# Kernel tuning notes

Measured on AMD Instinct MI355X. Metric: run time of the kernel, lower is better.

## Reference

```python
import math
import jax, jax.numpy as jnp
from jax import lax
import numpy as np

D_MODEL = 1024
BATCH = 8
SEQ = 8192
DEPTH = 1

GRID_W = 64
CTX_LEN = 256
DA_HEADS = 8
DA_DH = 64
DA_DV = 2 * DA_DH
Q_BLOCK = 128
GLA_HEADS = 4
GLA_DK = D_MODEL // (2 * GLA_HEADS)
GLA_DV = D_MODEL // GLA_HEADS
GLA_GATE_RANK = 16
GLA_GATE_NORM = 16.0
GLA_CHUNK = 64
D_FF = 4 * D_MODEL
ROPE_THETA = 10000.0
ROPE_AXIS_DIM = DA_DH // 2
N_BRANCH = 2
N_MOD = 6
EPS = 1e-6
IN_WIDTHS = (DA_HEADS * 2 * DA_DH,
             DA_HEADS * 2 * DA_DH,
             DA_HEADS * DA_DV,
             GLA_HEADS * GLA_DK,
             GLA_HEADS * GLA_DK,
             GLA_HEADS * GLA_DV,
             2 * GLA_GATE_RANK,
             GLA_HEADS * GLA_DV,
             N_BRANCH * D_MODEL)
D_IN = sum(IN_WIDTHS)


def rms_norm(x, gain):
    xf = x.astype(jnp.float32)
    y = xf * lax.rsqrt(jnp.mean(xf * xf, axis=-1, keepdims=True) + EPS)
    return (y * gain.astype(jnp.float32)).astype(x.dtype)


def modulate(x, shift, scale):
    return x * (1.0 + scale) + shift


def axial_angles(T):
    rows = T // GRID_W
    r, col = jnp.meshgrid(jnp.arange(rows), jnp.arange(GRID_W), indexing='ij')
    inv = ROPE_THETA ** (-jnp.arange(0, ROPE_AXIS_DIM, 2, dtype=jnp.float32) / ROPE_AXIS_DIM)
    ang_r = r.reshape(-1, 1).astype(jnp.float32) * inv
    ang_c = col.reshape(-1, 1).astype(jnp.float32) * inv
    return ang_r, ang_c


def rotate_half_pairs(x, ang):
    cos = jnp.cos(ang)[:, None, None, :].astype(x.dtype)
    sin = jnp.sin(ang)[:, None, None, :].astype(x.dtype)
    x1, x2 = jnp.split(x, 2, axis=-1)
    return jnp.concatenate([x1 * cos - x2 * sin, x2 * cos + x1 * sin], axis=-1)


def axial_rope(x, ang_r, ang_c):
    return jnp.concatenate([rotate_half_pairs(x[..., :ROPE_AXIS_DIM], ang_r),
                            rotate_half_pairs(x[..., ROPE_AXIS_DIM:], ang_c)], axis=-1)


def diff_attend(q, k, v, lam):
    B, Tq = q.shape[:2]
    nblk = Tq // Q_BLOCK
    qb = q.reshape(B, nblk, Q_BLOCK, DA_HEADS, 2, DA_DH).swapaxes(0, 1)
    scale = DA_DH ** -0.5

    def block(qi):
        s = jnp.einsum('bqhcd,bkhcd->bhcqk', qi, k).astype(jnp.float32) * scale
        p = jax.nn.softmax(s, axis=-1)
        p = p[:, :, 0] - lam * p[:, :, 1]
        return jnp.einsum('bhqk,bkhe->bqhe', p.astype(v.dtype), v)

    o = lax.map(block, qb)
    return o.swapaxes(0, 1).reshape(B, Tq, DA_HEADS, DA_DV)


def gla_chunk_scan(q, k, v, g, state):
    B, H, T, _ = q.shape
    dv = v.shape[-1]
    n = T // GLA_CHUNK

    def chunks(a):
        return jnp.moveaxis(a.astype(jnp.float32).reshape(B, H, n, GLA_CHUNK, a.shape[-1]), 2, 0)

    tri = jnp.tril(jnp.ones((GLA_CHUNK, GLA_CHUNK), dtype=bool))[:, :, None]

    def step(S, inp):
        qc, kc, vc, gc = inp
        b = jnp.cumsum(gc, axis=2)
        o_inter = jnp.einsum('bhik,bhkv->bhiv', qc * jnp.exp(b), S)
        diff = b[:, :, :, None, :] - b[:, :, None, :, :]
        decay = jnp.where(tri, jnp.exp(jnp.where(tri, diff, 0.0)), 0.0)
        A = jnp.einsum('bhik,bhjk,bhijk->bhij', qc, kc, decay)
        o_intra = jnp.einsum('bhij,bhjv->bhiv', A, vc)
        b_last = b[:, :, -1:]
        S = jnp.exp(b_last)[:, :, 0, :, None] * S + jnp.einsum(
            'bhjk,bhjv->bhkv', kc * jnp.exp(b_last - b), vc)
        return S, o_inter + o_intra

    S, o = lax.scan(step, state.astype(jnp.float32), (chunks(q), chunks(k), chunks(v), chunks(g)))
    return jnp.moveaxis(o, 0, 2).reshape(B, H, T, dv), S


def gla_final_state(k, v, g):
    b = jnp.cumsum(g.astype(jnp.float32), axis=2)
    w = jnp.exp(b[:, :, -1:] - b)
    return jnp.einsum('bhtk,bhtv->bhkv', k.astype(jnp.float32) * w, v.astype(jnp.float32))


def flip_t(a):
    return jnp.flip(a, axis=2)


def gla_bidir(q, k, v, g_f, g_b, S_f, S_b):
    o_f, _ = gla_chunk_scan(q, k, v, g_f, S_f)
    o_b, _ = gla_chunk_scan(flip_t(q), flip_t(k), flip_t(v), flip_t(g_b), S_b)
    return o_f + flip_t(o_b)


def project(h, w_in, w_gate_up, b_gate_up):
    B, T = h.shape[:2]
    parts = jnp.split(h @ w_in, np.cumsum(IN_WIDTHS)[:-1].tolist(), axis=-1)
    da_q, da_k, da_v, gq, gk, gv, g_low, g_out, merge = parts
    da_q = da_q.reshape(B, T, DA_HEADS, 2, DA_DH)
    da_k = da_k.reshape(B, T, DA_HEADS, 2, DA_DH)
    da_v = da_v.reshape(B, T, DA_HEADS, DA_DV)

    def heads(a, d):
        return a.reshape(B, T, GLA_HEADS, d).transpose(0, 2, 1, 3)

    gq = heads(gq, GLA_DK) * (GLA_DK ** -0.5)
    gk = heads(gk, GLA_DK)
    gv = heads(gv, GLA_DV)
    gate = jnp.einsum('btzr,zrk->btzk', g_low.reshape(B, T, 2, GLA_GATE_RANK), w_gate_up) + b_gate_up
    gate = jax.nn.log_sigmoid(gate.astype(jnp.float32)) / GLA_GATE_NORM
    g_f = heads(gate[:, :, 0], GLA_DK)
    g_b = heads(gate[:, :, 1], GLA_DK)
    return da_q, da_k, da_v, gq, gk, gv, g_f, g_b, g_out, merge


def finish_and_merge(o_da, o_gla, g_out, merge, p, lam_init):
    B, T = o_da.shape[:2]
    y_da = (rms_norm(o_da, p['da_head_norm']) * (1.0 - lam_init)).reshape(B, T, DA_HEADS * DA_DV)
    o_gla = jnp.swapaxes(o_gla, 1, 2).astype(g_out.dtype)
    y_gla = (rms_norm(o_gla, p['gla_head_norm'])
             * jax.nn.silu(g_out.reshape(B, T, GLA_HEADS, GLA_DV))).reshape(B, T, GLA_HEADS * GLA_DV)
    gates = jax.nn.sigmoid(merge).reshape(B, T, N_BRANCH, D_MODEL)
    y = gates[:, :, 0] * (y_da @ p['w_branch_da']) + gates[:, :, 1] * (y_gla @ p['w_branch_gla'])
    return y @ p['w_out']


def sq_relu_mlp(h, w_ff1, w_ff2):
    return jnp.square(jax.nn.relu(h @ w_ff1)) @ w_ff2


def trunk_layer(x, ctx, mod_lat, mod_ctx, p, layer_idx, update_ctx):
    T = x.shape[1]
    lam_init = 0.8 - 0.6 * math.exp(-0.3 * layer_idx)
    f32 = jnp.float32
    lam = (jnp.exp(jnp.sum(p['lambda_q1'].astype(f32) * p['lambda_k1'].astype(f32)))
           - jnp.exp(jnp.sum(p['lambda_q2'].astype(f32) * p['lambda_k2'].astype(f32))) + lam_init)
    sh1, sc1, gt1, sh2, sc2, gt2 = jnp.split(mod_lat, N_MOD, axis=-1)
    csh1, csc1, cgt1, csh2, csc2, cgt2 = jnp.split(mod_ctx, N_MOD, axis=-1)

    h = modulate(rms_norm(x, p['pre_norm1']), sh1, sc1)
    hc = modulate(rms_norm(ctx, p['pre_norm1']), csh1, csc1)
    da_q, da_k, da_v, gq, gk, gv, g_f, g_b, g_out, merge = project(h, p['w_in'], p['w_gate_up'], p['b_gate_up'])
    cda_q, cda_k, cda_v, cgq, cgk, cgv, cg_f, cg_b, cg_out, cmerge = project(hc, p['w_in'], p['w_gate_up'], p['b_gate_up'])

    ang_r, ang_c = axial_angles(T)
    q_lat = axial_rope(da_q, ang_r, ang_c)
    k_lat = axial_rope(da_k, ang_r, ang_c)
    k_all = jnp.concatenate([k_lat, cda_k], axis=1)
    v_all = jnp.concatenate([da_v, cda_v], axis=1)
    o_da = diff_attend(q_lat, k_all, v_all, lam)

    S_f = gla_final_state(cgk, cgv, cg_f)
    S_b = gla_final_state(flip_t(cgk), flip_t(cgv), flip_t(cg_b))
    o_gla = gla_bidir(gq, gk, gv, g_f, g_b, S_f, S_b)

    y = finish_and_merge(o_da, o_gla, g_out, merge, p, lam_init)
    x_new = x + gt1 * rms_norm(y, p['post_norm1'])

    h2 = modulate(rms_norm(x_new, p['pre_norm2']), sh2, sc2)
    x_new = x_new + gt2 * rms_norm(sq_relu_mlp(h2, p['w_ff1'], p['w_ff2']), p['post_norm2'])

    if update_ctx:
        o_da_c = diff_attend(cda_q, cda_k, cda_v, lam)
        zero_state = jnp.zeros_like(S_f)
        o_gla_c = gla_bidir(cgq, cgk, cgv, cg_f, cg_b, zero_state, zero_state)
        yc = finish_and_merge(o_da_c, o_gla_c, cg_out, cmerge, p, lam_init)
        ctx = ctx + cgt1 * rms_norm(yc, p['post_norm1'])
        hc2 = modulate(rms_norm(ctx, p['pre_norm2']), csh2, csc2)
        ctx = ctx + cgt2 * rms_norm(sq_relu_mlp(hc2, p['w_ff1'], p['w_ff2']), p['post_norm2'])
    return x_new, ctx


def setup_inputs(seed: int = 0) -> dict:
    key = jax.random.key(seed)
    ks = jax.random.split(key, 26)
    D = D_MODEL
    nrm = jax.random.normal
    f32 = jnp.float32

    def gain(k, d):
        return 1.0 + 0.05 * nrm(k, (DEPTH, d), f32)

    return {
        'x': nrm(ks[0], (BATCH, SEQ, D), f32),
        'c': nrm(ks[1], (BATCH, D), f32),
        'ctx': nrm(ks[2], (BATCH, CTX_LEN, D), f32),
        'c_ctx': nrm(ks[3], (D,), f32),
        'w_mod': nrm(ks[4], (DEPTH, D, N_MOD * D), f32) * (0.5 * D ** -0.5),
        'b_mod': 0.01 * nrm(ks[5], (DEPTH, N_MOD * D), f32),
        'pre_norm1': gain(ks[6], D),
        'w_in': nrm(ks[7], (DEPTH, D, D_IN), f32) * D ** -0.5,
        'w_gate_up': nrm(ks[8], (DEPTH, 2, GLA_GATE_RANK, GLA_HEADS * GLA_DK), f32) * GLA_GATE_RANK ** -0.5,
        'b_gate_up': 0.1 * nrm(ks[9], (DEPTH, 2, GLA_HEADS * GLA_DK), f32),
        'lambda_q1': 0.1 * nrm(ks[10], (DEPTH, DA_DH), f32),
        'lambda_k1': 0.1 * nrm(ks[11], (DEPTH, DA_DH), f32),
        'lambda_q2': 0.1 * nrm(ks[12], (DEPTH, DA_DH), f32),
        'lambda_k2': 0.1 * nrm(ks[13], (DEPTH, DA_DH), f32),
        'da_head_norm': gain(ks[14], DA_DV),
        'gla_head_norm': gain(ks[15], GLA_DV),
        'w_branch_da': nrm(ks[16], (DEPTH, DA_HEADS * DA_DV, D), f32) * (DA_HEADS * DA_DV) ** -0.5,
        'w_branch_gla': nrm(ks[17], (DEPTH, GLA_HEADS * GLA_DV, D), f32) * (GLA_HEADS * GLA_DV) ** -0.5,
        'w_out': nrm(ks[18], (DEPTH, D, D), f32) * D ** -0.5,
        'post_norm1': gain(ks[19], D),
        'pre_norm2': gain(ks[20], D),
        'w_ff1': nrm(ks[21], (DEPTH, D, D_FF), f32) * D ** -0.5,
        'w_ff2': nrm(ks[22], (DEPTH, D_FF, D), f32) * D_FF ** -0.5,
        'post_norm2': gain(ks[23], D),
    }


def reference(x, c, ctx, c_ctx, w_mod, b_mod, pre_norm1, w_in, w_gate_up, b_gate_up,
              lambda_q1, lambda_k1, lambda_q2, lambda_k2, da_head_norm, gla_head_norm,
              w_branch_da, w_branch_gla, w_out, post_norm1, pre_norm2, w_ff1, w_ff2, post_norm2):
    for layer in range(DEPTH):
        mod_lat = (jax.nn.silu(c) @ w_mod[layer] + b_mod[layer])[:, None, :]
        mod_ctx = (jax.nn.silu(c_ctx) @ w_mod[layer] + b_mod[layer])[None, None, :]
        p = {
            'pre_norm1': pre_norm1[layer], 'w_in': w_in[layer],
            'w_gate_up': w_gate_up[layer], 'b_gate_up': b_gate_up[layer],
            'lambda_q1': lambda_q1[layer], 'lambda_k1': lambda_k1[layer],
            'lambda_q2': lambda_q2[layer], 'lambda_k2': lambda_k2[layer],
            'da_head_norm': da_head_norm[layer], 'gla_head_norm': gla_head_norm[layer],
            'w_branch_da': w_branch_da[layer], 'w_branch_gla': w_branch_gla[layer],
            'w_out': w_out[layer], 'post_norm1': post_norm1[layer],
            'pre_norm2': pre_norm2[layer], 'w_ff1': w_ff1[layer], 'w_ff2': w_ff2[layer],
            'post_norm2': post_norm2[layer],
        }
        x, ctx = trunk_layer(x, ctx, mod_lat, mod_ctx, p, layer, layer + 1 < DEPTH)
    return x
```

## Files before the change

kernel.hip:

```cpp
#include <hip/hip_runtime.h>
#include <hip/hip_cooperative_groups.h>
#include <cstdio>
namespace cg = cooperative_groups;

typedef unsigned short bf16_t;
typedef short bf16x8 __attribute__((ext_vector_type(8)));
typedef float f32x16 __attribute__((ext_vector_type(16)));
typedef float f32x4 __attribute__((ext_vector_type(4)));
typedef float f32x2 __attribute__((ext_vector_type(2)));
typedef __bf16 bf2_t __attribute__((ext_vector_type(2)));
typedef _Float16 h4_t __attribute__((ext_vector_type(4)));

#define DI __device__ __forceinline__
#define MFMA32(a, b, c) __builtin_amdgcn_mfma_f32_32x32x16_bf16((a), (b), (c), 0, 0, 0)

constexpr int NT = 512;
constexpr int TLAT = 8192, NB = 8, NLAT = 65536, NROW = 67584, TKV = 8448;
constexpr float EPS = 1e-6f;
constexpr size_t MiB = 1048576;
constexpr size_t OFF_WIN = 0;
constexpr size_t OFF_WDA = OFF_WIN + 8448ull * 1024 * 2;
constexpr size_t OFF_WGLA = OFF_WDA + 2 * MiB;
constexpr size_t OFF_WOUT = OFF_WGLA + 2 * MiB;
constexpr size_t OFF_WFF1 = OFF_WOUT + 2 * MiB;
// ... 18 lines not shown
constexpr size_t R_BB = R_Q + 66 * MiB;
constexpr size_t R_OF = R_K + 4 * MiB;
constexpr size_t R_OB = R_VT;
constexpr size_t R_YGLA = R_SG;
constexpr size_t R_Y = R_GVT;
constexpr size_t R_Y2 = R_SG;
constexpr size_t R_H2 = R_H;
constexpr size_t R_U = R_Q;
constexpr size_t R_Y3 = R_GVT;

struct Params {
    const float *x, *c, *ctx, *c_ctx, *w_mod, *b_mod, *pre_norm1, *w_in, *w_gate_up, *b_gate_up;
    const float *lq1, *lk1, *lq2, *lk2, *da_hn, *gla_hn, *w_bda, *w_bgla, *w_out, *post_norm1, *pre_norm2, *w_ff1, *w_ff2, *post_norm2;
    float* out;
    char* ws;
};

DI unsigned pk2(float a, float b) { f32x2 v = {a, b}; bf2_t r = __builtin_convertvector(v, bf2_t); return __builtin_bit_cast(unsigned, r); }
DI bf16_t bf1(float a) { __bf16 r = (__bf16)a; return __builtin_bit_cast(unsigned short, r); }
DI float bflo(unsigned v) { return __uint_as_float(v << 16); }
DI float bfhi(unsigned v) { return __uint_as_float(v & 0xffff0000u); }
DI float wave_sum(float v) {
#pragma unroll
    for (int o = 32; o >= 1; o >>= 1) v += __shfl_xor(v, o);
    return v;
}
DI int get_tid() { int t = threadIdx.x; asm volatile("" : "+v"(t)); return t; }
DI float sigmoidf_(float x) { return __builtin_amdgcn_rcpf(1.0f + __expf(-x)); }

template <int MODE>
DI void repack(const float* __restrict__ src, int K, int Nsrc, bf16_t* __restrict__ dst, int Nd, long gtid, long gsz) {
    const long total = (long)Nd * (K / 8);
    for (long it = gtid; it < total; it += gsz) {
        const int n = (int)(it % Nd), kc = (int)(it / Nd);
        int col = n; bool valid = true;
        if (MODE == 1) { if (n < 5120) col = n; else if (n < 8192) col = n + 32; else if (n < 8224) col = n - 8192 + 5120; else valid = false; }
        float v[8];
#pragma unroll
        for (int j = 0; j < 8; ++j) v[j] = valid ? src[(size_t)(kc * 8 + j) * Nsrc + col] : 0.f;
        uint4 o; o.x = pk2(v[0], v[1]); o.y = pk2(v[2], v[3]); o.z = pk2(v[4], v[5]); o.w = pk2(v[6], v[7]);
        *(uint4*)(dst + (size_t)n * K + kc * 8) = o;
    }
}

DI void sincos_acc(float a, float& s, float& c) {
    const float q = rintf(a * 0.63661977236758134f);
    float r = fmaf(-q, 1.5703125f, a); r = fmaf(-q, 4.837512969970703125e-4f, r); r = fmaf(-q, 7.54978995489188216e-8f, r);
    const float r2 = r * r;
    const float sp = r + r * r2 * (-1.6666666666e-1f + r2 * (8.3333333333e-3f + r2 * (-1.98412698e-4f + r2 * 2.7557319e-6f)));
    const float cp = 1.0f + r2 * (-0.5f + r2 * (4.16666666667e-2f + r2 * (-1.38888888889e-3f + r2 * (2.48015873e-5f + r2 * -2.75573192e-7f))));
    const int qi = ((int)q) & 3;
    s = (qi == 0) ? sp : (qi == 1) ? cp : (qi == 2) ? -sp : -cp;
    c = (qi == 0) ? cp : (qi == 1) ? -sp : (qi == 2) ? -cp : sp;
}

DI void phase_prep(const Params& p, char* smem) {
    const int tid = get_tid();
    const long gsz = (long)gridDim.x * NT, gtid = (long)blockIdx.x * NT + tid;
    char* ws = p.ws;
    repack<1>(p.w_in, 1024, 8224, (bf16_t*)(ws + OFF_WIN), 8448, gtid, gsz);
    repack<0>(p.w_bda, 1024, 1024, (bf16_t*)(ws + OFF_WDA), 1024, gtid, gsz);
    if (gtid < 256) ((float*)(ws + OFF_KMAX))[gtid] = 0.f;
    if (gtid < 2048) {
        const int pos = (int)gtid >> 4, f = (int)gtid & 15;
        const float inv = exp2f(-(float)f * (13.287712379549449f / 16.0f));
        float s, c; sincos_acc((float)pos * inv, s, c);
        float* rt = (float*)(ws + OFF_ROPE);
        rt[gtid] = c; rt[2048 + gtid] = s;
    }
    float* sil = (float*)smem;
    float* modp = (float*)(ws + OFF_MODP);
    for (int item = blockIdx.x; item < 192; item += gridDim.x) {
        const int cb = item % 12, ks = item / 12;
        __syncthreads();
        for (int i = tid; i < 9 * 64; i += NT) {
            const int r = i >> 6, kk = i & 63;
            const float v = (r < 8) ? p.c[r * 1024 + ks * 64 + kk] : p.c_ctx[ks * 64 + kk];
            sil[i] = v * sigmoidf_(v);
        }
        __syncthreads();
        const int n = cb * 512 + tid;
        float acc[9];
#pragma unroll
        for (int r = 0; r < 9; ++r) acc[r] = 0.f;
        for (int kk = 0; kk < 64; ++kk) {
            const float w = p.w_mod[(size_t)(ks * 64 + kk) * 6144 + n];
#pragma unroll
            for (int r = 0; r < 9; ++r) acc[r] = fmaf(sil[r * 64 + kk], w, acc[r]);
        }
#pragma unroll
        for (int r = 0; r < 9; ++r) modp[(size_t)(ks * 9 + r) * 6144 + n] = acc[r];
    }
}

DI void load_mod(const Params& p, int r, int which, float* dst) {
    const float* modp = (const float*)(p.ws + OFF_MODP);
    for (int n = threadIdx.x; n < 1024; n += NT) {
        float a = p.b_mod[which * 1024 + n];
#pragma unroll
        for (int ks = 0; ks < 16; ++ks) a += modp[(size_t)(ks * 9 + r) * 6144 + which * 1024 + n];
        dst[n] = a;
    }
}

DI void h_row2(const Params& p, const float* md, bf16_t* H, int rowA, int rowB, int lane) {
    const float* sa = rowA < NLAT ? p.x + (size_t)rowA * 1024 : p.ctx + (size_t)(rowA - NLAT) * 1024;
    const float* sbp = rowB < NLAT ? p.x + (size_t)rowB * 1024 : p.ctx + (size_t)(rowB - NLAT) * 1024;
    f32x4 va[4], vb[4]; float sa2 = 0.f, sb2 = 0.f;
#pragma unroll
    for (int j = 0; j < 4; ++j) { va[j] = *(const f32x4*)(sa + lane * 4 + 256 * j); vb[j] = *(const f32x4*)(sbp + lane * 4 + 256 * j); }
#pragma unroll
    for (int j = 0; j < 4; ++j) {
        sa2 += va[j].x * va[j].x + va[j].y * va[j].y + va[j].z * va[j].z + va[j].w * va[j].w;
        sb2 += vb[j].x * vb[j].x + vb[j].y * vb[j].y + vb[j].z * vb[j].z + vb[j].w * vb[j].w;
    }
    sa2 = wave_sum(sa2); sb2 = wave_sum(sb2);
    const float ra = rsqrtf(sa2 * (1.0f / 1024.0f) + EPS), rb = rsqrtf(sb2 * (1.0f / 1024.0f) + EPS);
#pragma unroll
    for (int j = 0; j < 4; ++j) {
        const int col = lane * 4 + 256 * j;
        const f32x4 g = *(const f32x4*)(p.pre_norm1 + col);
        const f32x4 sh = *(const f32x4*)(md + col), sc = *(const f32x4*)(md + 1024 + col);
        float oa[4], ob[4];
#pragma unroll
        for (int e = 0; e < 4; ++e) { const float gm = g[e] * (1.f + sc[e]); oa[e] = va[j][e] * ra * gm + sh[e]; ob[e] = vb[j][e] * rb * gm + sh[e]; }
        uint2 o; o.x = pk2(oa[0], oa[1]); o.y = pk2(oa[2], oa[3]);
        *(uint2*)(H + (size_t)rowA * 1024 + col) = o;
        o.x = pk2(ob[0], ob[1]); o.y = pk2(ob[2], ob[3]);
        *(uint2*)(H + (size_t)rowB * 1024 + col) = o;
    }
}

DI void phase_h(const Params& p, char* smem) {
    float* md = (float*)smem;
    const int tid = get_tid(), lane = tid & 63, w = tid >> 6;
    bf16_t* H = (bf16_t*)(p.ws + R_H);
    for (int tile = blockIdx.x; tile < 256; tile += gridDim.x) {
        __syncthreads();
        load_mod(p, tile >> 5, 0, md); load_mod(p, tile >> 5, 1, md + 1024);
        __syncthreads();
        for (int i = 0; i < 16; ++i) h_row2(p, md, H, tile * 256 + w * 32 + i, tile * 256 + w * 32 + 16 + i, lane);
    }
    __syncthreads();
    load_mod(p, 8, 0, md); load_mod(p, 8, 1, md + 1024);
    __syncthreads();
    for (int r2 = blockIdx.x * 8 + w; r2 < 1024; r2 += gridDim.x * 8) h_row2(p, md, H, NLAT + 2 * r2, NLAT + 2 * r2 + 1, lane);
}

typedef __attribute__((address_space(3))) unsigned lds_u32;
DI lds_u32* to_lds(const void* p) { return (lds_u32*)(unsigned)(size_t)p; }
#define GLDS16(src, dst) __builtin_amdgcn_global_load_lds((const unsigned*)(src), to_lds(dst), 16, 0, 0)

#define MFMA16(a, b, c) __builtin_amdgcn_mfma_f32_16x16x32_bf16((a), (b), (c), 0, 0, 0)
template <bool SWAP, class Epi>
DI void gemm_tile(const bf16_t* A, int lda, const bf16_t* B, int ldb, int K, int m0, int n0, bool first, bool has_next, int nm0, int nn0, char* smem, Epi& epi) {
    const int tid = get_tid(), lane = tid & 63, w = tid >> 6, wm = w >> 2, wn = w & 3, l15 = lane & 15, q = lane >> 4;
    f32x4 acc[8][4];
#pragma unroll
    for (int i = 0; i < 8; ++i)
#pragma unroll
        for (int j = 0; j < 4; ++j) acc[i][j] = (f32x4){0.f, 0.f, 0.f, 0.f};
    const int srow = 8 * w + (lane >> 3), schunk = (lane & 7) ^ (4 * (w & 1) + (lane >> 4));
    const bf16_t* ga = A + (size_t)(m0 + srow) * lda + schunk * 8;
    const bf16_t* gb = B + (size_t)(n0 + srow) * ldb + schunk * 8;
    const bf16_t* nga = A + (size_t)(nm0 + srow) * lda + schunk * 8;
    const bf16_t* ngb = B + (size_t)(nn0 + srow) * ldb + schunk * 8;
    const int sw = (l15 >> 1) & 7;
    const int aofs = (128 * wm + l15) * 128, bofs = 32768 + (64 * wn + l15) * 128;
    char* sdst = smem + w * 1024;
#define GEMM_STAGE(pa, pb, buf, kt_) do { _Pragma("unroll") for (int i = 0; i < 4; ++i) { \
        GLDS16(pa + (size_t)i * 64 * lda + (kt_) * 64, sdst + (buf) * 65536 + i * 8192); \
        GLDS16(pb + (size_t)i * 64 * ldb + (kt_) * 64, sdst + (buf) * 65536 + 32768 + i * 8192); } } while (0)
    if (first) {
        GEMM_STAGE(ga, gb, 0, 0);
        asm volatile("s_waitcnt vmcnt(0)" ::: "memory");
        __syncthreads();
    }
    const int KT = K >> 6;
    for (int kt = 0; kt < KT; ++kt) {
        const int cur = kt & 1;
        if (kt + 1 < KT) GEMM_STAGE(ga, gb, cur ^ 1, kt + 1);
        else if (has_next) GEMM_STAGE(nga, ngb, cur ^ 1, 0);
        const char* sb = smem + cur * 65536;
#pragma unroll
        for (int kk = 0; kk < 2; ++kk) {
            const int co = ((4 * kk + q) ^ sw) << 4;
            bf16x8 af[8], bf[4];
#pragma unroll
            for (int mi = 0; mi < 8; ++mi) af[mi] = *(const bf16x8*)(sb + aofs + mi * 2048 + co);
#pragma unroll
            for (int ni = 0; ni < 4; ++ni) bf[ni] = *(const bf16x8*)(sb + bofs + ni * 2048 + co);
#pragma unroll
            for (int mi = 0; mi < 8; ++mi)
#pragma unroll
                for (int ni = 0; ni < 4; ++ni) acc[mi][ni] = SWAP ? MFMA16(af[mi], bf[ni], acc[mi][ni]) : MFMA16(bf[ni], af[mi], acc[mi][ni]);
        }
        asm volatile("s_waitcnt vmcnt(0)" ::: "memory");
        __syncthreads();
    }
#undef GEMM_STAGE
#pragma unroll
    for (int mi = 0; mi < 8; ++mi) {
        if constexpr (SWAP) {
#pragma unroll
            for (int ni = 0; ni < 4; ++ni) epi.vt(m0 + 128 * wm + 16 * mi + 4 * q, n0 + 64 * wn + 16 * ni + l15, acc[mi][ni]);
        } else epi(m0 + 128 * wm + 16 * mi + l15, n0 + 64 * wn, acc[mi], q);
        asm volatile("" ::: "memory");
    }
}

DI void tile_map(int id, int MT, int NTl, int& mt, int& nt) {
    const int x = id & 7, local = id >> 3, mtx = MT >> 3;
    const int full = mtx >> 2, per = 4 * NTl;
    int patch = local / per, wv = local - patch * per, pm = 4;
    if (patch >= full) { patch = full; wv = local - full * per; pm = mtx - full * 4; }
    const int mo = wv % pm; nt = wv / pm;
    mt = (patch * 4 + mo) * 8 + x;
}

DI void tile_map_in(int id, int& mt, int& nt) {
    if (id < 8448) { tile_map(id, 256, 33, mt, nt); return; }
    const int id2 = id - 8448, k = id2 >> 3;
    mt = 256 + (id2 & 7);
    nt = k < 8 ? 4 + k : k < 10 ? 14 + (k - 8) : k < 14 ? 16 + (k - 10) : 32;
}
template <bool VSWAP, class Epi>
DI void gemm_phase_ex(const bf16_t* A, int lda, const bf16_t* B, int ldb, int K, int MT, int NTl, char* smem, Epi& epi, int bid, int nblk) {
    const int total = VSWAP ? 8448 + 120 : MT * NTl;
    bool first = true;
    for (int id = bid; id < total; id += nblk) {
        int mt, nt, mt2 = 0, nt2 = 0;
        if (VSWAP) tile_map_in(id, mt, nt); else tile_map(id, MT, NTl, mt, nt);
        const bool has_next = id + nblk < total;
        if (has_next) { if (VSWAP) tile_map_in(id + nblk, mt2, nt2); else tile_map(id + nblk, MT, NTl, mt2, nt2); }
        if constexpr (VSWAP) { if (Epi::is_vt(nt)) { gemm_tile<true>(A, lda, B, ldb, K, mt * 256, nt * 256, first, has_next, mt2 * 256, nt2 * 256, smem, epi); first = false; continue; } }
        gemm_tile<false>(A, lda, B, ldb, K, mt * 256, nt * 256, first, has_next, mt2 * 256, nt2 * 256, smem, epi);
        first = false;
    }
}
template <class Epi>
DI void gemm_phase(const bf16_t* A, int lda, const bf16_t* B, int ldb, int K, int MT, int NTl, char* smem, Epi& epi) {
    gemm_phase_ex<false>(A, lda, B, ldb, K, MT, NTl, smem, epi, blockIdx.x, gridDim.x);
}

DI float xhalf_max(float v) {
    typedef unsigned u32x2 __attribute__((ext_vector_type(2)));
    const unsigned u = __float_as_uint(v);
    const u32x2 r = __builtin_amdgcn_permlane32_swap(u, u, false, false);
    return fmaxf(__uint_as_float(r[0]), __uint_as_float(r[1]));
}
DI float xhalf_sum(float v) {
    typedef unsigned u32x2 __attribute__((ext_vector_type(2)));
    const unsigned u = __float_as_uint(v);
    const u32x2 r = __builtin_amdgcn_permlane32_swap(u, u, false, false);
    return __uint_as_float(r[0]) + __uint_as_float(r[1]);
}
template <class Epi>
DI void gemm_panel(const bf16_t* A, int lda, const bf16_t* B, int ldb, int K, int panel, int NTl, char* smem, Epi& epi) {
    for (int nt = 0; nt < NTl; ++nt)
        gemm_tile<false>(A, lda, B, ldb, K, panel * 256, nt * 256, nt == 0, nt + 1 < NTl, panel * 256, (nt + 1) * 256, smem, epi);
}

DI float quad_sum(float v) { v += __shfl_xor(v, 16); v += __shfl_xor(v, 32); return v; }
struct EpiIn {
    bf16_t *Q, *Kk, *Vt, *gq, *gk, *gvT, *sg, *mg; float* glow; const float* rope; float* kmax;
    static DI bool is_vt(int nt) { return (nt >= 8 && nt < 12) || (nt >= 16 && nt < 20); }
    DI void vt(int row0, int col, const f32x4& v) const {
        int b, t;
        if (row0 < NLAT) { b = row0 >> 13; t = row0 & 8191; } else { const int r2 = row0 - NLAT; b = r2 >> 8; t = TLAT + (r2 & 255); }
        bf16_t* dst;
        if (col < 3072) { const int c = col - 2048; dst = Vt + (size_t)((b * 8 + (c >> 7)) * 128 + (c & 127)) * TKV + t; }
        else { const int c = col - 4096; dst = gvT + (size_t)((b * 4 + (c >> 8)) * 256 + (c & 255)) * TKV + t; }
        uint2 u; u.x = pk2(v[0], v[1]); u.y = pk2(v[2], v[3]);
        *(uint2*)dst = u;
    }
    DI void operator()(int row, int cb, const f32x4 (&v)[4], int q) const {
        if (cb >= 8224) return;
        const bool lat = row < NLAT;
        int b, t;
        if (lat) { b = row >> 13; t = row & 8191; } else { const int r2 = row - NLAT; b = r2 >> 8; t = TLAT + (r2 & 255); }
        if (cb < 2048) {
            const bool isq = cb < 1024;
            if (isq && !lat) return;
            const int c = cb & 1023, head = c >> 7, comp = (c >> 6) & 1;
            f32x4 o[4];
            if (lat) {
#pragma unroll
                for (int half = 0; half < 2; ++half) {
                    const int pos = half ? (t & 63) : (t >> 6);
                    const f32x4 c4 = *(const f32x4*)(rope + pos * 16 + 4 * q), s4 = *(const f32x4*)(rope + 2048 + pos * 16 + 4 * q);
#pragma unroll
                    for (int j = 0; j < 4; ++j) {
                        const float x1 = v[2 * half][j], x2 = v[2 * half + 1][j];
                        o[2 * half][j] = x1 * c4[j] - x2 * s4[j];
                        o[2 * half + 1][j] = x2 * c4[j] + x1 * s4[j];
                    }
                }
            } else {
#pragma unroll
                for (int ni = 0; ni < 4; ++ni) o[ni] = v[ni];
            }
            if (!isq) {
#pragma unroll
                for (int half = 0; half < 2; ++half) {
                    float ssq = 0.f;
#pragma unroll
                    for (int j = 0; j < 4; ++j) ssq += o[2 * half][j] * o[2 * half][j] + o[2 * half + 1][j] * o[2 * half + 1][j];
                    ssq = quad_sum(ssq);
#pragma unroll
                    for (int of = 8; of >= 1; of >>= 1) ssq = fmaxf(ssq, __shfl_xor(ssq, of));
                    if ((threadIdx.x & 63) == 0) atomicMax((unsigned*)(kmax + ((b * 8 + head) * 2 + comp) * 2 + half), __float_as_uint(ssq));
                }
            }
            const float scl = isq ? 0.125f * 1.4426950408889634f : 1.0f;
            bf16_t* dst = isq ? Q + ((size_t)((b * 8 + head) * 2 + comp) * TLAT + t) * 64 : Kk + ((size_t)((b * 8 + head) * 2 + comp) * TKV + t) * 64;
#pragma unroll
            for (int ni = 0; ni < 4; ++ni) {
                uint2 u; u.x = pk2(o[ni][0] * scl, o[ni][1] * scl); u.y = pk2(o[ni][2] * scl, o[ni][3] * scl);
                *(uint2*)(dst + 16 * ni + 4 * q) = u;
            }
        } else if (cb < 3072) {
        } else if (cb < 4096) {
            const bool isq = cb < 3584;
            if (isq && !lat) return;
            const int c = (cb - 3072) & 511;
            const float scl = isq ? 0.08838834764831845f : 1.0f;
            bf16_t* dst = (isq ? gq : gk) + (size_t)row * 512 + c;
#pragma unroll
            for (int ni = 0; ni < 4; ++ni) {
                uint2 u; u.x = pk2(v[ni][0] * scl, v[ni][1] * scl); u.y = pk2(v[ni][2] * scl, v[ni][3] * scl);
                *(uint2*)(dst + 16 * ni + 4 * q) = u;
            }
        } else if (cb < 5120) {
        } else if (cb < 6144) {
            if (!lat) return;
            bf16_t* dst = sg + (size_t)row * 1024 + (cb - 5120);
#pragma unroll
            for (int ni = 0; ni < 4; ++ni) {
                float s[4];
#pragma unroll
                for (int j = 0; j < 4; ++j) { const float xx = v[ni][j]; s[j] = xx * sigmoidf_(xx); }
                uint2 u; u.x = pk2(s[0], s[1]); u.y = pk2(s[2], s[3]);
                *(uint2*)(dst + 16 * ni + 4 * q) = u;
            }
        } else if (cb < 8192) {
            if (!lat) return;
            bf16_t* dst = mg + (size_t)row * 2048 + (cb - 6144);
#pragma unroll
            for (int ni = 0; ni < 4; ++ni) {
                uint2 u; u.x = pk2(sigmoidf_(v[ni][0]), sigmoidf_(v[ni][1])); u.y = pk2(sigmoidf_(v[ni][2]), sigmoidf_(v[ni][3]));
                *(uint2*)(dst + 16 * ni + 4 * q) = u;
            }
        } else {
            float* dst = glow + (size_t)row * 32;
#pragma unroll
            for (int ni = 0; ni < 2; ++ni) *(f32x4*)(dst + 16 * ni + 4 * q) = v[ni];
        }
    }
};

struct EpiGate0 {
    bf16_t* mg;
    DI void operator()(int row, int cb, const f32x4 (&v)[4], int q) const {
#pragma unroll
        for (int ni = 0; ni < 4; ++ni) {
            const int col = cb + 16 * ni + 4 * q;
            const uint2 m = *(const uint2*)(mg + (size_t)row * 2048 + col);
            uint2 u; u.x = pk2(v[ni][0] * bflo(m.x), v[ni][1] * bfhi(m.x)); u.y = pk2(v[ni][2] * bflo(m.y), v[ni][3] * bfhi(m.y));
            *(uint2*)(mg + (size_t)row * 2048 + col) = u;
        }
    }
};
struct EpiGate1 {
    bf16_t* Y; const bf16_t* mg;
    DI void operator()(int row, int cb, const f32x4 (&v)[4], int q) const {
#pragma unroll
        for (int ni = 0; ni < 4; ++ni) {
            const int col = cb + 16 * ni + 4 * q;
            const uint2 m = *(const uint2*)(mg + (size_t)row * 2048 + 1024 + col);
            const uint2 pr = *(const uint2*)(mg + (size_t)row * 2048 + col);
            uint2 u; u.x = pk2(bflo(pr.x) + v[ni][0] * bflo(m.x), bfhi(pr.x) + v[ni][1] * bfhi(m.x));
            u.y = pk2(bflo(pr.y) + v[ni][2] * bflo(m.y), bfhi(pr.y) + v[ni][3] * bfhi(m.y));
            *(uint2*)(Y + (size_t)row * 1024 + col) = u;
        }
    }
};
template <int ACT>
struct EpiStore {
    bf16_t* O; int ldo;
    DI void operator()(int row, int cb, const f32x4 (&v)[4], int q) const {
#pragma unroll
        for (int ni = 0; ni < 4; ++ni) {
            float s[4];
#pragma unroll
            for (int j = 0; j < 4; ++j) { float xx = v[ni][j]; if (ACT == 1) { xx = fmaxf(xx, 0.f); xx = xx * xx; } s[j] = xx; }
            uint2 u; u.x = pk2(s[0], s[1]); u.y = pk2(s[2], s[3]);
            *(uint2*)(O + (size_t)row * ldo + cb + 16 * ni + 4 * q) = u;
        }
    }
};

DI float quad_max(float v) { v = fmaxf(v, __shfl_xor(v, 16)); v = fmaxf(v, __shfl_xor(v, 32)); return v; }
DI bf16x8 pack8(const f32x4& a, const f32x4& b) {
    typedef unsigned u32x4 __attribute__((ext_vector_type(4)));
    const u32x4 u = {pk2(a[0], a[1]), pk2(a[2], a[3]), pk2(b[0], b[1]), pk2(b[2], b[3])};
    return __builtin_bit_cast(bf16x8, u);
}

template <bool FAST>
DI void attn_kloop(char* smem, char* sdst, const bf16_t* gk0, const bf16_t* gk1, const bf16_t* gv, bool first, bool has_next, const bf16_t* ngk0, const bf16_t* ngk1, const bf16_t* ngv,
                   int comp, int krow0, int ksw, int l15, int qd, const bf16x8 (&qf)[2][2], f32x4 (&O)[2][8], float (&m)[2], float (&l)[2]) {
#define ATT_STAGE_P(pk0, pk1, pv, buf, kt_) do { _Pragma("unroll") for (int jj = 0; jj < 2; ++jj) { \
            GLDS16(pk0 + (size_t)((kt_) * 128 + 64 * jj) * 64, sdst + (buf) * 65536 + jj * 8192); \
            GLDS16(pk1 + (size_t)((kt_) * 128 + 64 * jj) * 64, sdst + (buf) * 65536 + 16384 + jj * 8192); } \
            _Pragma("unroll") for (int jj = 0; jj < 4; ++jj) GLDS16(pv + (size_t)(32 * jj) * TKV + (kt_) * 128, sdst + (buf) * 65536 + 32768 + jj * 8192); } while (0)
#define ATT_STAGE(buf, kt_) ATT_STAGE_P(gk0, gk1, gv, buf, kt_)
#define KFRAG(sub_, t_, kd_) (*(const bf16x8*)(skc + (32 * (sub_) + krow0 + 4 * (t_)) * 128 + (((4 * (kd_) + qd) ^ ksw) << 4)))
#define VFRAG(sub_, dt_) (*(const bf16x8*)(sb + 32768 + (16 * (dt_) + l15) * 256 + (((4 * (sub_) + qd) ^ l15) << 4)))
    if (first) {
        ATT_STAGE(0, 0);
        asm volatile("s_waitcnt vmcnt(0)" ::: "memory");
        __syncthreads();
    }
    f32x4 sinit[2], Ls[2];
#pragma unroll
    for (int qt = 0; qt < 2; ++qt) { const float v0 = FAST ? -m[qt] : 0.f; sinit[qt] = (f32x4){v0, v0, v0, v0}; Ls[qt] = (f32x4){0.f, 0.f, 0.f, 0.f}; }
    constexpr int NKT = TKV / 128;
    for (int kt = 0; kt < NKT; ++kt) {
        const int cur = kt & 1;
        if (kt + 1 < NKT) ATT_STAGE(cur ^ 1, kt + 1);
        else if (has_next) ATT_STAGE_P(ngk0, ngk1, ngv, cur ^ 1, 0);
        const char* sb = smem + cur * 65536;
        const char* skc = sb + comp * 16384;
        if (FAST) {
            bf16x8 kf[2][2];
#pragma unroll
            for (int t = 0; t < 2; ++t)
#pragma unroll
                for (int kd = 0; kd < 2; ++kd) kf[t][kd] = KFRAG(0, t, kd);
            f32x4 Sn[2][2];
#pragma unroll
            for (int qt = 0; qt < 2; ++qt)
#pragma unroll
                for (int t = 0; t < 2; ++t) { Sn[qt][t] = MFMA16(kf[t][0], qf[qt][0], sinit[qt]); Sn[qt][t] = MFMA16(kf[t][1], qf[qt][1], Sn[qt][t]); }
            const bf16x8 ones = {0x3F80, 0x3F80, 0x3F80, 0x3F80, 0x3F80, 0x3F80, 0x3F80, 0x3F80};
#pragma unroll
            for (int sub = 0; sub < 4; ++sub) {
                f32x4 Sc[2][2];
#pragma unroll
                for (int qt = 0; qt < 2; ++qt)
#pragma unroll
                    for (int t = 0; t < 2; ++t) Sc[qt][t] = Sn[qt][t];
                bf16x8 va[4], vb[4];
#pragma unroll
                for (int dt = 0; dt < 4; ++dt) va[dt] = VFRAG(sub, dt);
                if (sub < 3) {
#pragma unroll
                    for (int t = 0; t < 2; ++t)
#pragma unroll
                        for (int kd = 0; kd < 2; ++kd) kf[t][kd] = KFRAG(sub + 1, t, kd);
                }
                __builtin_amdgcn_sched_barrier(0);
                bf16x8 pb[2];
#pragma unroll
                for (int qt = 0; qt < 2; ++qt) {
                    f32x4 p0, p1;
#pragma unroll
                    for (int i = 0; i < 4; ++i) { p0[i] = __builtin_amdgcn_exp2f(Sc[qt][0][i]); p1[i] = __builtin_amdgcn_exp2f(Sc[qt][1][i]); }
                    pb[qt] = pack8(p0, p1);
                }
#pragma unroll
                for (int dt = 0; dt < 4; ++dt) vb[dt] = VFRAG(sub, 4 + dt);
                __builtin_amdgcn_sched_barrier(0);
#pragma unroll
                for (int dt = 0; dt < 4; ++dt) {
                    O[0][dt] = MFMA16(va[dt], pb[0], O[0][dt]);
                    O[1][dt] = MFMA16(va[dt], pb[1], O[1][dt]);
                    if (sub < 3) Sn[dt >> 1][dt & 1] = MFMA16(kf[dt & 1][0], qf[dt >> 1][0], sinit[dt >> 1]);
                }
#pragma unroll
                for (int dt = 0; dt < 4; ++dt) {
                    O[0][4 + dt] = MFMA16(vb[dt], pb[0], O[0][4 + dt]);
                    O[1][4 + dt] = MFMA16(vb[dt], pb[1], O[1][4 + dt]);
                    if (sub < 3) Sn[dt >> 1][dt & 1] = MFMA16(kf[dt & 1][1], qf[dt >> 1][1], Sn[dt >> 1][dt & 1]);
                }
                Ls[0] = MFMA16(ones, pb[0], Ls[0]);
                Ls[1] = MFMA16(ones, pb[1], Ls[1]);
            }
        } else {
#pragma unroll 1
            for (int sub = 0; sub < 4; ++sub) {
                f32x4 S[2][2];
#pragma unroll
                for (int qt = 0; qt < 2; ++qt)
#pragma unroll
                    for (int t = 0; t < 2; ++t) { S[qt][t] = MFMA16(KFRAG(sub, t, 0), qf[qt][0], sinit[qt]); S[qt][t] = MFMA16(KFRAG(sub, t, 1), qf[qt][1], S[qt][t]); }
                bf16x8 pb[2];
#pragma unroll
                for (int qt = 0; qt < 2; ++qt) {
                    float mt = fmaxf(fmaxf(fmaxf(S[qt][0][0], S[qt][0][1]), fmaxf(S[qt][0][2], S[qt][0][3])), fmaxf(fmaxf(S[qt][1][0], S[qt][1][1]), fmaxf(S[qt][1][2], S[qt][1][3])));
                    mt = quad_max(mt);
                    if (mt > m[qt]) {
                        const float al = __builtin_amdgcn_exp2f(m[qt] - mt);
                        l[qt] *= al;
#pragma unroll
                        for (int dt = 0; dt < 8; ++dt) O[qt][dt] *= al;
                        m[qt] = mt;
                    }
                    f32x4 p0, p1;
#pragma unroll
                    for (int i = 0; i < 4; ++i) { p0[i] = __builtin_amdgcn_exp2f(S[qt][0][i] - m[qt]); p1[i] = __builtin_amdgcn_exp2f(S[qt][1][i] - m[qt]); l[qt] += p0[i] + p1[i]; }
                    pb[qt] = pack8(p0, p1);
                }
#pragma unroll
                for (int dt = 0; dt < 8; ++dt) {
                    const bf16x8 vf = VFRAG(sub, dt);
                    O[0][dt] = MFMA16(vf, pb[0], O[0][dt]);
                    O[1][dt] = MFMA16(vf, pb[1], O[1][dt]);
                }
            }
        }
        asm volatile("s_waitcnt vmcnt(0)" ::: "memory");
        __syncthreads();
    }
#undef ATT_STAGE
#undef ATT_STAGE_P
#undef KFRAG
#undef VFRAG
    if (FAST) { l[0] = Ls[0][0]; l[1] = Ls[1][0]; }
    else { l[0] = quad_sum(l[0]); l[1] = quad_sum(l[1]); }
}

DI void phase_attn(const Params& p, char* smem) {
    const int tid = get_tid(), lane = tid & 63, w = tid >> 6, l15 = lane & 15, qd = lane >> 4;
    const int g = w >> 1, comp = w & 1;
    const bf16_t* Q = (const bf16_t*)(p.ws + R_Q);
    const bf16_t* Kk = (const bf16_t*)(p.ws + R_K);
    const bf16_t* Vt = (const bf16_t*)(p.ws + R_VT);
    const float* kmax = (const float*)(p.ws + OFF_KMAX);
    bf16_t* YDA = (bf16_t*)(p.ws + R_H);
    float d1 = 0.f, d2 = 0.f;
    for (int i = 0; i < 64; ++i) { d1 += p.lq1[i] * p.lk1[i]; d2 += p.lq2[i] * p.lk2[i]; }
    const float lam = __expf(d1) - __expf(d2) + 0.2f;
    const int krs = 8 * w + (lane >> 3), kcs = (lane & 7) ^ (((lane >> 4) & 1) | ((w & 3) << 1));
    const int vrs = 4 * w + (lane >> 4), vcs = (lane & 15) ^ ((4 * w + (lane >> 4)) & 15);
    const int krow0 = 8 * (l15 >> 2) + (l15 & 3);
    const int ksw = ((l15 >> 1) & 1) | (((l15 >> 2) & 3) << 1);
    float* xbuf = (float*)(smem + 65536) + g * 4096;
    char* sdst = smem + w * 1024;
    for (int id = blockIdx.x; id < 4096; id += gridDim.x) {
// ... 479 lines not shown
```

Measured before the change: 8.039 ms.

## Rewrite GEMM tile main loop as 8-wave ping-pong pipeline with quadrant MMA

Replaces the double-buffered 256x256 GEMM tile loop with a finer-grained schedule. A and B are staged in half-tiles across two buffers, waves work on 128x128 quadrants (2x2 blocks of 64x32 per wave), and LDS reads, async global-to-LDS loads and MFMA bursts are interleaved using explicit barriers, s_setprio and sched_barrier. A staggered barrier by wave row offsets the two wave groups so one computes while the other loads. The epilogues are adapted to 32-column fragments, and the cross-tile prefetch of the next tile's first K slab is dropped. The intent is to hide load latency behind MFMA work, at the cost of more barriers and a fragile hand-tuned schedule.

```diff
diff --git a/kernel.hip b/kernel.hip
--- a/kernel.hip
+++ b/kernel.hip
@@ -194,61 +194,104 @@
 #define GLDS16(src, dst) __builtin_amdgcn_global_load_lds((const unsigned*)(src), to_lds(dst), 16, 0, 0)
 
 #define MFMA16(a, b, c) __builtin_amdgcn_mfma_f32_16x16x32_bf16((a), (b), (c), 0, 0, 0)
+DI void stage_rc8(int b, int& R, int& C) { const int st = b >> 10, sb = b & 1023, swz = sb ^ (((sb >> 9) & 1) << 5); R = (st >> 1) * 16 + (swz >> 6); C = (st & 1) * 32 + ((swz & 63) >> 1); }
 template <bool SWAP, class Epi>
-DI void gemm_tile(const bf16_t* A, int lda, const bf16_t* B, int ldb, int K, int m0, int n0, bool first, bool has_next, int nm0, int nn0, char* smem, Epi& epi) {
-    const int tid = get_tid(), lane = tid & 63, w = tid >> 6, wm = w >> 2, wn = w & 3, l15 = lane & 15, q = lane >> 4;
-    f32x4 acc[8][4];
-#pragma unroll
-    for (int i = 0; i < 8; ++i)
-#pragma unroll
-        for (int j = 0; j < 4; ++j) acc[i][j] = (f32x4){0.f, 0.f, 0.f, 0.f};
-    const int srow = 8 * w + (lane >> 3), schunk = (lane & 7) ^ (4 * (w & 1) + (lane >> 4));
-    const bf16_t* ga = A + (size_t)(m0 + srow) * lda + schunk * 8;
-    const bf16_t* gb = B + (size_t)(n0 + srow) * ldb + schunk * 8;
-    const bf16_t* nga = A + (size_t)(nm0 + srow) * lda + schunk * 8;
-    const bf16_t* ngb = B + (size_t)(nn0 + srow) * ldb + schunk * 8;
-    const int sw = (l15 >> 1) & 7;
-    const int aofs = (128 * wm + l15) * 128, bofs = 32768 + (64 * wn + l15) * 128;
+DI void gemm_tile(const bf16_t* A, int lda, const bf16_t* B, int ldb, int K, int m0, int n0, bool, bool, int, int, char* smem, Epi& epi) {
+    const int tid = get_tid(), lane = tid & 63, w = tid >> 6, wr = w >> 2, wc = w & 3, fr = lane & 15, fq = lane >> 4;
+    f32x4 acc[2][2][4][2];
+#pragma unroll
+    for (int a = 0; a < 2; ++a)
+#pragma unroll
+        for (int b = 0; b < 2; ++b)
+#pragma unroll
+            for (int m = 0; m < 4; ++m)
+#pragma unroll
+                for (int n = 0; n < 2; ++n) acc[a][b][m][n] = (f32x4){0.f, 0.f, 0.f, 0.f};
+    bf16x8 At[4][2], B0[2][2], B1[2][2];
+    int R0, C0, R1, C1; stage_rc8(tid * 16, R0, C0); stage_rc8(tid * 16 + 8192, R1, C1);
+    const char* Am = (const char*)(A + (size_t)m0 * lda); const char* Bn = (const char*)(B + (size_t)n0 * ldb);
+    const unsigned a0 = 2u * (unsigned)(R0 * lda + C0), a1 = 2u * (unsigned)(R1 * lda + C1), b0 = 2u * (unsigned)(R0 * ldb + C0), b1 = 2u * (unsigned)(R1 * ldb + C1);
+    const unsigned ahalf = 256u * (unsigned)lda, bhalf = 256u * (unsigned)ldb;
     char* sdst = smem + w * 1024;
-#define GEMM_STAGE(pa, pb, buf, kt_) do { _Pragma("unroll") for (int i = 0; i < 4; ++i) { \
-        GLDS16(pa + (size_t)i * 64 * lda + (kt_) * 64, sdst + (buf) * 65536 + i * 8192); \
-        GLDS16(pb + (size_t)i * 64 * ldb + (kt_) * 64, sdst + (buf) * 65536 + 32768 + i * 8192); } } while (0)
-    if (first) {
-        GEMM_STAGE(ga, gb, 0, 0);
-        asm volatile("s_waitcnt vmcnt(0)" ::: "memory");
-        __syncthreads();
-    }
-    const int KT = K >> 6;
-    for (int kt = 0; kt < KT; ++kt) {
-        const int cur = kt & 1;
-        if (kt + 1 < KT) GEMM_STAGE(ga, gb, cur ^ 1, kt + 1);
-        else if (has_next) GEMM_STAGE(nga, ngb, cur ^ 1, 0);
-        const char* sb = smem + cur * 65536;
-#pragma unroll
-        for (int kk = 0; kk < 2; ++kk) {
-            const int co = ((4 * kk + q) ^ sw) << 4;
-            bf16x8 af[8], bf[4];
-#pragma unroll
-            for (int mi = 0; mi < 8; ++mi) af[mi] = *(const bf16x8*)(sb + aofs + mi * 2048 + co);
-#pragma unroll
-            for (int ni = 0; ni < 4; ++ni) bf[ni] = *(const bf16x8*)(sb + bofs + ni * 2048 + co);
-#pragma unroll
-            for (int mi = 0; mi < 8; ++mi)
-#pragma unroll
-                for (int ni = 0; ni < 4; ++ni) acc[mi][ni] = SWAP ? MFMA16(af[mi], bf[ni], acc[mi][ni]) : MFMA16(bf[ni], af[mi], acc[mi][ni]);
-        }
-        asm volatile("s_waitcnt vmcnt(0)" ::: "memory");
-        __syncthreads();
-    }
-#undef GEMM_STAGE
-#pragma unroll
-    for (int mi = 0; mi < 8; ++mi) {
-        if constexpr (SWAP) {
-#pragma unroll
-            for (int ni = 0; ni < 4; ++ni) epi.vt(m0 + 128 * wm + 16 * mi + 4 * q, n0 + 64 * wn + 16 * ni + l15, acc[mi][ni]);
-        } else epi(m0 + 128 * wm + 16 * mi + l15, n0 + 64 * wn, acc[mi], q);
-        asm volatile("" ::: "memory");
-    }
+    const int loff = (fr * 64 + fq * 16) ^ ((fr >> 3) << 5);
+    const int aoff = wr * 8192 + loff, boff = wc * 4096 + loff;
+#define SA8(b, h) (((b) * 2 + (h)) * 16384)
+#define SB8(b, h) ((4 + (b) * 2 + (h)) * 16384)
+#define STAGE_A(b, h, kt_) do { GLDS16(Am + (a0 + (h) * ahalf + (unsigned)(kt_) * 128u), sdst + SA8(b, h)); GLDS16(Am + (a1 + (h) * ahalf + (unsigned)(kt_) * 128u), sdst + SA8(b, h) + 8192); } while (0)
+#define STAGE_B(b, h, kt_) do { GLDS16(Bn + (b0 + (h) * bhalf + (unsigned)(kt_) * 128u), sdst + SB8(b, h)); GLDS16(Bn + (b1 + (h) * bhalf + (unsigned)(kt_) * 128u), sdst + SB8(b, h) + 8192); } while (0)
+#define LDA8(dst, b, h) do { _Pragma("unroll") for (int m = 0; m < 4; ++m) _Pragma("unroll") for (int k = 0; k < 2; ++k) \
+        dst[m][k] = *(const bf16x8*)(smem + SA8(b, h) + aoff + (m * 2 + k) * 1024); } while (0)
+#define LDB8(dst, b, h) do { _Pragma("unroll") for (int n = 0; n < 2; ++n) _Pragma("unroll") for (int k = 0; k < 2; ++k) \
+        dst[n][k] = *(const bf16x8*)(smem + SB8(b, h) + boff + (n * 2 + k) * 1024); } while (0)
+#define MMA8(ai, bj, Af, Bf) do { __builtin_amdgcn_s_setprio(1); \
+        _Pragma("unroll") for (int m = 0; m < 4; ++m) _Pragma("unroll") for (int n = 0; n < 2; ++n) _Pragma("unroll") for (int k = 0; k < 2; ++k) \
+            acc[ai][bj][m][n] = SWAP ? MFMA16(Af[m][k], Bf[n][k], acc[ai][bj][m][n]) : MFMA16(Bf[n][k], Af[m][k], acc[ai][bj][m][n]); \
+        __builtin_amdgcn_s_setprio(0); } while (0)
+#define WAIT_V(n) asm volatile("s_waitcnt vmcnt(" #n ")" ::: "memory")
+#define WAIT_L(n) asm volatile("s_waitcnt lgkmcnt(" #n ")" ::: "memory")
+#define BAR8 __builtin_amdgcn_s_barrier()
+#define SCHED8 __builtin_amdgcn_sched_barrier(0)
+    const int nt = K >> 6;
+    WAIT_V(0);
+    STAGE_B(0, 0, 0); STAGE_A(0, 0, 0); STAGE_B(0, 1, 0); STAGE_A(0, 1, 0);
+    if (wr == 1) BAR8;
+    WAIT_V(4); BAR8;
+    STAGE_B(1, 0, 1); STAGE_A(1, 0, 1); STAGE_B(1, 1, 1);
+    WAIT_V(6); BAR8;
+    for (int t = 0; t < nt - 2; t += 2) {
+        LDB8(B0, 0, 0); SCHED8; LDA8(At, 0, 0); STAGE_A(1, 1, t + 1);
+        WAIT_L(8); BAR8; WAIT_L(0); MMA8(0, 0, At, B0); BAR8; SCHED8;
+        LDB8(B1, 0, 1); STAGE_B(0, 0, t + 2);
+        BAR8; WAIT_L(0); MMA8(0, 1, At, B1); BAR8;
+        LDA8(At, 0, 1); STAGE_A(0, 0, t + 2);
+        BAR8; WAIT_L(0); MMA8(1, 0, At, B0); BAR8; SCHED8;
+        STAGE_B(0, 1, t + 2);
+        WAIT_V(6); BAR8; MMA8(1, 1, At, B1); BAR8;
+        LDB8(B0, 1, 0); SCHED8; LDA8(At, 1, 0); STAGE_A(0, 1, t + 2);
+        WAIT_L(8); BAR8; WAIT_L(0); MMA8(0, 0, At, B0); BAR8; SCHED8;
+        LDB8(B1, 1, 1); STAGE_B(1, 0, t + 3);
+        BAR8; WAIT_L(0); MMA8(0, 1, At, B1); BAR8;
+        LDA8(At, 1, 1); STAGE_A(1, 0, t + 3);
+        BAR8; WAIT_L(0); MMA8(1, 0, At, B0); BAR8; SCHED8;
+        STAGE_B(1, 1, t + 3);
+        WAIT_V(6); BAR8; MMA8(1, 1, At, B1); BAR8;
+    }
+    {
+        LDB8(B0, 0, 0); LDA8(At, 0, 0); STAGE_A(1, 1, nt - 1);
+        BAR8; WAIT_L(0); MMA8(0, 0, At, B0); BAR8;
+        LDB8(B1, 0, 1); BAR8; WAIT_L(0); MMA8(0, 1, At, B1); BAR8;
+        LDA8(At, 0, 1); WAIT_V(4); BAR8; WAIT_L(0); MMA8(1, 0, At, B0); MMA8(1, 1, At, B1); BAR8;
+    }
+    {
+        LDB8(B0, 1, 0); LDA8(At, 1, 0); WAIT_V(2); BAR8; WAIT_L(0); MMA8(0, 0, At, B0); BAR8;
+        LDB8(B1, 1, 1); WAIT_V(0); BAR8; WAIT_L(0); MMA8(0, 1, At, B1); BAR8;
+        LDA8(At, 1, 1); BAR8; WAIT_L(0); MMA8(1, 0, At, B0); MMA8(1, 1, At, B1); BAR8;
+    }
+    if (wr == 0) BAR8;
+#undef SA8
+#undef SB8
+#undef STAGE_A
+#undef STAGE_B
+#undef LDA8
+#undef LDB8
+#undef MMA8
+#undef WAIT_V
+#undef WAIT_L
+#undef BAR8
+#undef SCHED8
+    const int tid2 = get_tid(), wr2 = (tid2 >> 6) >> 2, wc2 = (tid2 >> 6) & 3, fr2 = tid2 & 15, fq2 = (tid2 & 63) >> 4;
+#pragma unroll
+    for (int ai = 0; ai < 2; ++ai)
+#pragma unroll
+        for (int bj = 0; bj < 2; ++bj)
+#pragma unroll
+            for (int m = 0; m < 4; ++m) {
+                if constexpr (SWAP) {
+#pragma unroll
+                    for (int n = 0; n < 2; ++n) epi.vt(m0 + ai * 128 + wr2 * 64 + m * 16 + 4 * fq2, n0 + bj * 128 + wc2 * 32 + n * 16 + fr2, acc[ai][bj][m][n]);
+                } else epi(m0 + ai * 128 + wr2 * 64 + m * 16 + fr2, n0 + bj * 128 + wc2 * 32, acc[ai][bj][m], fq2);
+                if (m & 1) asm volatile("" ::: "memory");
+            }
 }
 
 DI void tile_map(int id, int MT, int NTl, int& mt, int& nt) {
@@ -316,7 +359,7 @@
         uint2 u; u.x = pk2(v[0], v[1]); u.y = pk2(v[2], v[3]);
         *(uint2*)dst = u;
     }
-    DI void operator()(int row, int cb, const f32x4 (&v)[4], int q) const {
+    DI void operator()(int row, int cb, const f32x4 (&v)[2], int q) const {
         if (cb >= 8224) return;
         const bool lat = row < NLAT;
         int b, t;
@@ -324,42 +367,33 @@
         if (cb < 2048) {
             const bool isq = cb < 1024;
             if (isq && !lat) return;
-            const int c = cb & 1023, head = c >> 7, comp = (c >> 6) & 1;
-            f32x4 o[4];
+            const int c = cb & 1023, head = c >> 7, comp = (c >> 6) & 1, half = (c >> 5) & 1;
+            f32x4 o[2];
             if (lat) {
-#pragma unroll
-                for (int half = 0; half < 2; ++half) {
-                    const int pos = half ? (t & 63) : (t >> 6);
-                    const f32x4 c4 = *(const f32x4*)(rope + pos * 16 + 4 * q), s4 = *(const f32x4*)(rope + 2048 + pos * 16 + 4 * q);
-#pragma unroll
-                    for (int j = 0; j < 4; ++j) {
-                        const float x1 = v[2 * half][j], x2 = v[2 * half + 1][j];
-                        o[2 * half][j] = x1 * c4[j] - x2 * s4[j];
-                        o[2 * half + 1][j] = x2 * c4[j] + x1 * s4[j];
-                    }
-                }
-            } else {
-#pragma unroll
-                for (int ni = 0; ni < 4; ++ni) o[ni] = v[ni];
-            }
+                const int pos = half ? (t & 63) : (t >> 6);
+                const f32x4 c4 = *(const f32x4*)(rope + pos * 16 + 4 * q), s4 = *(const f32x4*)(rope + 2048 + pos * 16 + 4 * q);
+#pragma unroll
+                for (int j = 0; j < 4; ++j) {
+                    const float x1 = v[0][j], x2 = v[1][j];
+                    o[0][j] = x1 * c4[j] - x2 * s4[j];
+                    o[1][j] = x2 * c4[j] + x1 * s4[j];
+                }
+            } else { o[0] = v[0]; o[1] = v[1]; }
             if (!isq) {
-#pragma unroll
-                for (int half = 0; half < 2; ++half) {
-                    float ssq = 0.f;
-#pragma unroll
-                    for (int j = 0; j < 4; ++j) ssq += o[2 * half][j] * o[2 * half][j] + o[2 * half + 1][j] * o[2 * half + 1][j];
-                    ssq = quad_sum(ssq);
-#pragma unroll
-                    for (int of = 8; of >= 1; of >>= 1) ssq = fmaxf(ssq, __shfl_xor(ssq, of));
-                    if ((threadIdx.x & 63) == 0) atomicMax((unsigned*)(kmax + ((b * 8 + head) * 2 + comp) * 2 + half), __float_as_uint(ssq));
-                }
+                float ssq = 0.f;
+#pragma unroll
+                for (int j = 0; j < 4; ++j) ssq += o[0][j] * o[0][j] + o[1][j] * o[1][j];
+                ssq = quad_sum(ssq);
+#pragma unroll
+                for (int of = 8; of >= 1; of >>= 1) ssq = fmaxf(ssq, __shfl_xor(ssq, of));
+                if ((threadIdx.x & 63) == 0) atomicMax((unsigned*)(kmax + ((b * 8 + head) * 2 + comp) * 2 + half), __float_as_uint(ssq));
             }
             const float scl = isq ? 0.125f * 1.4426950408889634f : 1.0f;
-            bf16_t* dst = isq ? Q + ((size_t)((b * 8 + head) * 2 + comp) * TLAT + t) * 64 : Kk + ((size_t)((b * 8 + head) * 2 + comp) * TKV + t) * 64;
-#pragma unroll
-            for (int ni = 0; ni < 4; ++ni) {
-                uint2 u; u.x = pk2(o[ni][0] * scl, o[ni][1] * scl); u.y = pk2(o[ni][2] * scl, o[ni][3] * scl);
-                *(uint2*)(dst + 16 * ni + 4 * q) = u;
+            bf16_t* dst = (isq ? Q + ((size_t)((b * 8 + head) * 2 + comp) * TLAT + t) * 64 : Kk + ((size_t)((b * 8 + head) * 2 + comp) * TKV + t) * 64) + 32 * half;
+#pragma unroll
+            for (int n = 0; n < 2; ++n) {
+                uint2 u; u.x = pk2(o[n][0] * scl, o[n][1] * scl); u.y = pk2(o[n][2] * scl, o[n][3] * scl);
+                *(uint2*)(dst + 16 * n + 4 * q) = u;
             }
         } else if (cb < 3072) {
         } else if (cb < 4096) {
@@ -369,60 +403,60 @@
             const float scl = isq ? 0.08838834764831845f : 1.0f;
             bf16_t* dst = (isq ? gq : gk) + (size_t)row * 512 + c;
 #pragma unroll
-            for (int ni = 0; ni < 4; ++ni) {
-                uint2 u; u.x = pk2(v[ni][0] * scl, v[ni][1] * scl); u.y = pk2(v[ni][2] * scl, v[ni][3] * scl);
-                *(uint2*)(dst + 16 * ni + 4 * q) = u;
+            for (int n = 0; n < 2; ++n) {
+                uint2 u; u.x = pk2(v[n][0] * scl, v[n][1] * scl); u.y = pk2(v[n][2] * scl, v[n][3] * scl);
+                *(uint2*)(dst + 16 * n + 4 * q) = u;
             }
         } else if (cb < 5120) {
         } else if (cb < 6144) {
             if (!lat) return;
             bf16_t* dst = sg + (size_t)row * 1024 + (cb - 5120);
 #pragma unroll
-            for (int ni = 0; ni < 4; ++ni) {
+            for (int n = 0; n < 2; ++n) {
                 float s[4];
 #pragma unroll
-                for (int j = 0; j < 4; ++j) { const float xx = v[ni][j]; s[j] = xx * sigmoidf_(xx); }
+                for (int j = 0; j < 4; ++j) { const float xx = v[n][j]; s[j] = xx * sigmoidf_(xx); }
                 uint2 u; u.x = pk2(s[0], s[1]); u.y = pk2(s[2], s[3]);
-                *(uint2*)(dst + 16 * ni + 4 * q) = u;
+                *(uint2*)(dst + 16 * n + 4 * q) = u;
             }
         } else if (cb < 8192) {
             if (!lat) return;
             bf16_t* dst = mg + (size_t)row * 2048 + (cb - 6144);
 #pragma unroll
-            for (int ni = 0; ni < 4; ++ni) {
-                uint2 u; u.x = pk2(sigmoidf_(v[ni][0]), sigmoidf_(v[ni][1])); u.y = pk2(sigmoidf_(v[ni][2]), sigmoidf_(v[ni][3]));
-                *(uint2*)(dst + 16 * ni + 4 * q) = u;
+            for (int n = 0; n < 2; ++n) {
+                uint2 u; u.x = pk2(sigmoidf_(v[n][0]), sigmoidf_(v[n][1])); u.y = pk2(sigmoidf_(v[n][2]), sigmoidf_(v[n][3]));
+                *(uint2*)(dst + 16 * n + 4 * q) = u;
             }
         } else {
             float* dst = glow + (size_t)row * 32;
 #pragma unroll
-            for (int ni = 0; ni < 2; ++ni) *(f32x4*)(dst + 16 * ni + 4 * q) = v[ni];
+            for (int n = 0; n < 2; ++n) *(f32x4*)(dst + 16 * n + 4 * q) = v[n];
         }
     }
 };
 
 struct EpiGate0 {
     bf16_t* mg;
-    DI void operator()(int row, int cb, const f32x4 (&v)[4], int q) const {
-#pragma unroll
-        for (int ni = 0; ni < 4; ++ni) {
-            const int col = cb + 16 * ni + 4 * q;
+    DI void operator()(int row, int cb, const f32x4 (&v)[2], int q) const {
+#pragma unroll
+        for (int n = 0; n < 2; ++n) {
+            const int col = cb + 16 * n + 4 * q;
             const uint2 m = *(const uint2*)(mg + (size_t)row * 2048 + col);
-            uint2 u; u.x = pk2(v[ni][0] * bflo(m.x), v[ni][1] * bfhi(m.x)); u.y = pk2(v[ni][2] * bflo(m.y), v[ni][3] * bfhi(m.y));
+            uint2 u; u.x = pk2(v[n][0] * bflo(m.x), v[n][1] * bfhi(m.x)); u.y = pk2(v[n][2] * bflo(m.y), v[n][3] * bfhi(m.y));
             *(uint2*)(mg + (size_t)row * 2048 + col) = u;
         }
     }
 };
 struct EpiGate1 {
     bf16_t* Y; const bf16_t* mg;
-    DI void operator()(int row, int cb, const f32x4 (&v)[4], int q) const {
-#pragma unroll
-        for (int ni = 0; ni < 4; ++ni) {
-            const int col = cb + 16 * ni + 4 * q;
+    DI void operator()(int row, int cb, const f32x4 (&v)[2], int q) const {
+#pragma unroll
+        for (int n = 0; n < 2; ++n) {
+            const int col = cb + 16 * n + 4 * q;
             const uint2 m = *(const uint2*)(mg + (size_t)row * 2048 + 1024 + col);
             const uint2 pr = *(const uint2*)(mg + (size_t)row * 2048 + col);
-            uint2 u; u.x = pk2(bflo(pr.x) + v[ni][0] * bflo(m.x), bfhi(pr.x) + v[ni][1] * bfhi(m.x));
-            u.y = pk2(bflo(pr.y) + v[ni][2] * bflo(m.y), bfhi(pr.y) + v[ni][3] * bfhi(m.y));
+            uint2 u; u.x = pk2(bflo(pr.x) + v[n][0] * bflo(m.x), bfhi(pr.x) + v[n][1] * bfhi(m.x));
+            u.y = pk2(bflo(pr.y) + v[n][2] * bflo(m.y), bfhi(pr.y) + v[n][3] * bfhi(m.y));
             *(uint2*)(Y + (size_t)row * 1024 + col) = u;
         }
     }
@@ -430,14 +464,14 @@
 template <int ACT>
 struct EpiStore {
     bf16_t* O; int ldo;
-    DI void operator()(int row, int cb, const f32x4 (&v)[4], int q) const {
-#pragma unroll
-        for (int ni = 0; ni < 4; ++ni) {
+    DI void operator()(int row, int cb, const f32x4 (&v)[2], int q) const {
+#pragma unroll
+        for (int n = 0; n < 2; ++n) {
             float s[4];
 #pragma unroll
-            for (int j = 0; j < 4; ++j) { float xx = v[ni][j]; if (ACT == 1) { xx = fmaxf(xx, 0.f); xx = xx * xx; } s[j] = xx; }
+            for (int j = 0; j < 4; ++j) { float xx = v[n][j]; if (ACT == 1) { xx = fmaxf(xx, 0.f); xx = xx * xx; } s[j] = xx; }
             uint2 u; u.x = pk2(s[0], s[1]); u.y = pk2(s[2], s[3]);
-            *(uint2*)(O + (size_t)row * ldo + cb + 16 * ni + 4 * q) = u;
+            *(uint2*)(O + (size_t)row * ldo + cb + 16 * n + 4 * q) = u;
         }
     }
 };
```

Result: faster. 7.865 ms (-2.2%).
